# Kernel optimization log

Hardware: AMD Instinct MI355X
Metric: run time of the kernel (lower is better)

Reference implementation:

```python
"""Hybrid YOCO-style decoder trunk: stick-breaking attention layers followed by
multi-head latent attention (MLA) layers that all read one shared compressed K/V,
with a 4-head memory cross-attention head group in every layer and a SwiGLU FFN.

Inputs:
  x         (BATCH, SEQ, D_MODEL) float32   residual stream
  mem       (BATCH, MEM_LEN, D_MODEL) float32 fixed memory tokens
  positions (BATCH, SEQ) int32             absolute positions (rotary key of MLA)
  plus all learned parameters (stacked per layer group).
Output:
  (BATCH, SEQ, D_MODEL) final-RMSNorm-ed residual stream.
"""
import jax, jax.numpy as jnp
from jax import lax


D_MODEL = 2048
BATCH = 16
SEQ = 2048
DEPTH = 4

N_A_LAYERS = DEPTH // 2
N_B_LAYERS = DEPTH - N_A_LAYERS
HEAD_DIM = 128
N_MIX_HEADS = D_MODEL // HEAD_DIM
MEM_HEADS = 4
SB_HEADS = N_MIX_HEADS - MEM_HEADS
MLA_HEADS = N_MIX_HEADS - MEM_HEADS
MLA_NOPE_DIM = 128
MLA_ROPE_DIM = 64
MLA_V_DIM = 128
Q_LORA_RANK = 512
KV_LORA_RANK = 512
MEM_LEN = 256
FFN_HIDDEN = -(-8 * D_MODEL // (3 * 256)) * 256
BLOCK_Q = 128
ROPE_THETA = 10000.0
RMS_EPS = 1e-6

A_IN_WIDTH = 3 * SB_HEADS * HEAD_DIM + MEM_HEADS * HEAD_DIM
B_IN_WIDTH = Q_LORA_RANK + MEM_HEADS * HEAD_DIM
A_OUT_WIDTH = SB_HEADS * HEAD_DIM + MEM_HEADS * HEAD_DIM
B_OUT_WIDTH = MLA_HEADS * MLA_V_DIM + MEM_HEADS * HEAD_DIM


def rmsnorm(x, g):
    x32 = x.astype(jnp.float32)
    y = x32 * lax.rsqrt(jnp.mean(x32 * x32, axis=-1, keepdims=True) + RMS_EPS)
    return y.astype(x.dtype) * g


def rope_tables(positions, dtype):
    half = MLA_ROPE_DIM // 2
    inv_freq = ROPE_THETA ** (-jnp.arange(half, dtype=jnp.float32) / half)
    ang = positions.astype(jnp.float32)[..., None] * inv_freq
    return jnp.cos(ang).astype(dtype), jnp.sin(ang).astype(dtype)


def apply_rope(x, cos, sin):
    half = x.shape[-1] // 2
    x1, x2 = x[..., :half], x[..., half:]
    return jnp.concatenate([x1 * cos - x2 * sin, x2 * cos + x1 * sin], axis=-1)


def to_query_blocks(t):
    b, s, h, d = t.shape
    return t.reshape(b, s // BLOCK_Q, BLOCK_Q, h, d).transpose(1, 0, 3, 2, 4)


def from_query_blocks(t):
    nb, b, h, bq, d = t.shape
    return t.transpose(1, 0, 3, 2, 4).reshape(b, nb * bq, h * d)


def stick_breaking_attention(q, k, v):
    """q, k, v: (B, S, H, D). A[t,s] = beta_ts * prod_{s<j<t} (1 - beta_tj), s < t."""
    seq = q.shape[1]
    scale = q.shape[-1] ** -0.5
    kh = k.transpose(0, 2, 1, 3)
    vh = v.transpose(0, 2, 1, 3)
    key_pos = jnp.arange(seq)
    starts = jnp.arange(seq // BLOCK_Q) * BLOCK_Q

    def one_block(args):
        q_blk, start = args
        z = jnp.einsum("bhqd,bhkd->bhqk", q_blk, kh).astype(jnp.float32) * scale
        query_pos = start + jnp.arange(BLOCK_Q)
        strictly_past = key_pos[None, :] < query_pos[:, None]
        log_keep = jnp.where(strictly_past, -jax.nn.softplus(z), 0.0)
        log_stick = lax.cumsum(log_keep, axis=3, reverse=True) - log_keep
        w = jnp.where(strictly_past, jnp.exp(jax.nn.log_sigmoid(z) + log_stick), 0.0)
        return jnp.einsum("bhqk,bhkd->bhqd", w.astype(vh.dtype), vh)

    out = lax.map(one_block, (to_query_blocks(q), starts))
    return from_query_blocks(out)


def mla_attention(q_nope, q_rope, k_nope, k_rope, v):
    """q_nope (B,S,H,128), q_rope (B,S,H,64), k_nope (B,S,H,128), k_rope (B,S,64), v (B,S,H,128)."""
    seq = q_nope.shape[1]
    scale = (MLA_NOPE_DIM + MLA_ROPE_DIM) ** -0.5
    knh = k_nope.transpose(0, 2, 1, 3)
    vh = v.transpose(0, 2, 1, 3)
    key_pos = jnp.arange(seq)
    starts = jnp.arange(seq // BLOCK_Q) * BLOCK_Q

    def one_block(args):
        qn, qr, start = args
        s = (jnp.einsum("bhqd,bhkd->bhqk", qn, knh)
             + jnp.einsum("bhqr,bkr->bhqk", qr, k_rope)).astype(jnp.float32) * scale
        causal = key_pos[None, :] <= (start + jnp.arange(BLOCK_Q))[:, None]
        p = jax.nn.softmax(jnp.where(causal, s, -jnp.inf), axis=-1)
        return jnp.einsum("bhqk,bhkd->bhqd", p.astype(vh.dtype), vh)

    out = lax.map(one_block, (to_query_blocks(q_nope), to_query_blocks(q_rope), starts))
    return from_query_blocks(out)


def memory_attention(q, k, v):
    """q (B,S,Hm,D); k, v (B,M,Hm,D) -> (B,S,Hm*D). Memory is fixed, so every position may read all of it."""
    b, s, hm, d = q.shape
    sc = jnp.einsum("bshd,bmhd->bhsm", q, k).astype(jnp.float32) * d ** -0.5
    p = jax.nn.softmax(sc, axis=-1)
    o = jnp.einsum("bhsm,bmhd->bshd", p.astype(v.dtype), v)
    return o.reshape(b, s, hm * d)


def swiglu(x, w_gate_up, w_down):
    gate, up = jnp.split(x @ w_gate_up, 2, axis=-1)
    return (jax.nn.silu(gate) * up) @ w_down


def shared_latent_kv(h, kv_norm_g, w_dkv, kv_latent_g, w_ukv, cos, sin):
    """Compressed latent K/V and decoupled rotary key, computed once from the stream after the last A layer."""
    b, s, _ = h.shape
    ckv = rmsnorm(h, kv_norm_g) @ w_dkv
    c_latent = rmsnorm(ckv[..., :KV_LORA_RANK], kv_latent_g)
    k_rope = apply_rope(ckv[..., KV_LORA_RANK:], cos, sin)
    kv = (c_latent @ w_ukv).reshape(b, s, MLA_HEADS, MLA_NOPE_DIM + MLA_V_DIM)
    return kv[..., :MLA_NOPE_DIM], k_rope, kv[..., MLA_NOPE_DIM:]


def setup_inputs(seed: int = 0) -> dict:
    key = jax.random.key(seed)
    ks = jax.random.split(key, 24)

    def dense(k, shape):
        return jax.random.normal(k, shape, jnp.float32) * shape[-2] ** -0.5

    def gain(k, shape):
        return 1.0 + 0.02 * jax.random.normal(k, shape, jnp.float32)

    start = jax.random.randint(ks[2], (BATCH, 1), 0, 4096, dtype=jnp.int32)
    positions = start + jnp.arange(SEQ, dtype=jnp.int32)[None, :]
    return {
        "x": jax.random.normal(ks[0], (BATCH, SEQ, D_MODEL), jnp.float32),
        "mem": jax.random.normal(ks[1], (BATCH, MEM_LEN, D_MODEL), jnp.float32),
        "positions": positions,
        "attn_norm_g": gain(ks[3], (DEPTH, D_MODEL)),
        "ffn_norm_g": gain(ks[4], (DEPTH, D_MODEL)),
        "a_w_in": dense(ks[5], (N_A_LAYERS, D_MODEL, A_IN_WIDTH)),
        "a_w_out": dense(ks[6], (N_A_LAYERS, A_OUT_WIDTH, D_MODEL)),
        "b_w_in": dense(ks[7], (N_B_LAYERS, D_MODEL, B_IN_WIDTH)),
        "b_q_norm_g": gain(ks[8], (N_B_LAYERS, Q_LORA_RANK)),
        "b_w_uq": dense(ks[9], (N_B_LAYERS, Q_LORA_RANK, MLA_HEADS * (MLA_NOPE_DIM + MLA_ROPE_DIM))),
        "b_w_out": dense(ks[10], (N_B_LAYERS, B_OUT_WIDTH, D_MODEL)),
        "mem_norm_g": gain(ks[11], (D_MODEL,)),
        "w_mem_kv": dense(ks[12], (DEPTH, D_MODEL, 2 * MEM_HEADS * HEAD_DIM)),
        "kv_norm_g": gain(ks[13], (D_MODEL,)),
        "w_dkv": dense(ks[14], (D_MODEL, KV_LORA_RANK + MLA_ROPE_DIM)),
        "kv_latent_g": gain(ks[15], (KV_LORA_RANK,)),
        "w_ukv": dense(ks[16], (KV_LORA_RANK, MLA_HEADS * (MLA_NOPE_DIM + MLA_V_DIM))),
        "ffn_w_gu": dense(ks[17], (DEPTH, D_MODEL, 2 * FFN_HIDDEN)),
        "ffn_w_down": dense(ks[18], (DEPTH, FFN_HIDDEN, D_MODEL)),
        "final_norm_g": gain(ks[19], (D_MODEL,)),
    }


def reference(x, mem, positions, attn_norm_g, ffn_norm_g, a_w_in, a_w_out, b_w_in,
              b_q_norm_g, b_w_uq, b_w_out, mem_norm_g, w_mem_kv, kv_norm_g, w_dkv,
              kv_latent_g, w_ukv, ffn_w_gu, ffn_w_down, final_norm_g):
    b, s, _ = x.shape
    cos, sin = rope_tables(positions, x.dtype)
    mem_n = rmsnorm(mem, mem_norm_g)
    sb_w = SB_HEADS * HEAD_DIM
    mq_w = MEM_HEADS * HEAD_DIM
    h = x
    for layer in range(DEPTH):
        if layer == N_A_LAYERS:
            k_nope, k_rope, v_lat = shared_latent_kv(h, kv_norm_g, w_dkv, kv_latent_g, w_ukv, cos, sin)
        xn = rmsnorm(h, attn_norm_g[layer])
        mkv = (mem_n @ w_mem_kv[layer]).reshape(b, MEM_LEN, 2, MEM_HEADS, HEAD_DIM)
        if layer < N_A_LAYERS:
            proj = xn @ a_w_in[layer]
            q = proj[..., :sb_w].reshape(b, s, SB_HEADS, HEAD_DIM)
            k = proj[..., sb_w:2 * sb_w].reshape(b, s, SB_HEADS, HEAD_DIM)
            v = proj[..., 2 * sb_w:3 * sb_w].reshape(b, s, SB_HEADS, HEAD_DIM)
            q_mem = proj[..., 3 * sb_w:].reshape(b, s, MEM_HEADS, HEAD_DIM)
            mix = stick_breaking_attention(q, k, v)
            w_out = a_w_out[layer]
        else:
            i = layer - N_A_LAYERS
            proj = xn @ b_w_in[i]
            c_q = rmsnorm(proj[..., :Q_LORA_RANK], b_q_norm_g[i])
            q_mem = proj[..., Q_LORA_RANK:].reshape(b, s, MEM_HEADS, HEAD_DIM)
            q = (c_q @ b_w_uq[i]).reshape(b, s, MLA_HEADS, MLA_NOPE_DIM + MLA_ROPE_DIM)
            q_rope = apply_rope(q[..., MLA_NOPE_DIM:], cos[:, :, None, :], sin[:, :, None, :])
            mix = mla_attention(q[..., :MLA_NOPE_DIM], q_rope, k_nope, k_rope, v_lat)
            w_out = b_w_out[i]
        mem_out = memory_attention(q_mem, mkv[:, :, 0], mkv[:, :, 1])
        h = h + jnp.concatenate([mix, mem_out], axis=-1) @ w_out
        h = h + swiglu(rmsnorm(h, ffn_norm_g[layer]), ffn_w_gu[layer], ffn_w_down[layer])
    return rmsnorm(h, final_norm_g)
```

## Files before the change

### kernel.hip

```cpp
#include <hip/hip_runtime.h>
#include <cstdio>
#include <cstdint>

#ifndef MK_PER_PHASE
#define MK_PER_PHASE 0
#endif

#ifndef PROBE_ATT
#define PROBE_ATT 1
#endif
#ifndef PROBE_ATT_MAIN
#define PROBE_ATT_MAIN 1
#endif
#ifndef PROBE_ATT_MEM
#define PROBE_ATT_MEM 1
#endif
#ifndef PROBE_GU
#define PROBE_GU 1
#endif
#ifndef PROBE_PRO
#define PROBE_PRO 1
#endif
#ifndef PROBE_EPI
#define PROBE_EPI 1
#endif
#ifndef PROBE_NULL_DN
#define PROBE_NULL_DN 0
#endif
#ifndef PROBE_NULL_OUT
#define PROBE_NULL_OUT 0
#endif
#ifndef PROBE_NULL_AIN
#define PROBE_NULL_AIN 0
#endif
#ifndef PROBE_NULL_B
#define PROBE_NULL_B 0
#endif
#ifndef PROBE_EPI_WHICH
#define PROBE_EPI_WHICH 0
#endif
#ifndef PROBE_SPLIT_GU
#define PROBE_SPLIT_GU 0
#endif
#define LAS __attribute__((address_space(3)))
#define GAS __attribute__((address_space(1)))
typedef unsigned short bf16_t;
typedef short bf16x8 __attribute__((ext_vector_type(8)));
typedef short s16x4 __attribute__((ext_vector_type(4)));
typedef float f32x4 __attribute__((ext_vector_type(4)));
typedef float f32x16 __attribute__((ext_vector_type(16)));
typedef unsigned u32x4 __attribute__((ext_vector_type(4)));
typedef unsigned u32x2 __attribute__((ext_vector_type(2)));

constexpr int BATCH = 16, SEQ = 2048, DM = 2048, M = BATCH * SEQ;
constexpr int NH = 12, HD = 128, MEMH = 4, MEML = 256, MROWS = BATCH * MEML;
constexpr int FFN = 5632;
constexpr int A_IN = 5120, PB_LD = 1792, UQ_N = 2304, UKV_N = 3072, KVLD = 3072;
constexpr float RMS_EPS = 1e-6f;

constexpr size_t MiB = 1u << 20;
constexpr size_t WS_CTL = 0, CTL_ZERO_BYTES = 64 * 1024;
constexpr size_t WS_SS = 1 * MiB;
constexpr size_t WS_SSQ = 5 * MiB;
constexpr size_t WS_SSL = 6 * MiB;
constexpr size_t WS_COS = 7 * MiB;
constexpr size_t WS_SIN = 11 * MiB;
constexpr size_t WS_HB = 16 * MiB;
constexpr size_t WS_KV = 144 * MiB;
constexpr size_t WS_KR = 336 * MiB;
constexpr size_t WS_MEMKV = 340 * MiB;
constexpr size_t WS_MEMN = 372 * MiB;
constexpr size_t WS_BIG = 388 * MiB;
constexpr size_t WS_PROJ = WS_BIG;
constexpr size_t WS_PB = WS_BIG;
constexpr size_t WS_Q = WS_BIG + 112 * MiB;
constexpr size_t WS_MIX = WS_BIG + 320 * MiB;
constexpr size_t WS_HID = WS_BIG;
constexpr size_t WS_W = 836 * MiB;
constexpr size_t W_AIN = WS_W;
constexpr size_t W_AOUT = W_AIN + 40 * MiB;
constexpr size_t W_BIN = W_AOUT + 16 * MiB;
constexpr size_t W_UQ = W_BIN + 14 * MiB;
constexpr size_t W_BOUT = W_UQ + 5 * MiB;
constexpr size_t W_MEMKV = W_BOUT + 16 * MiB;
constexpr size_t W_UKV = W_MEMKV + 16 * MiB;
constexpr size_t W_GU = W_UKV + 3 * MiB;
constexpr size_t W_DN = W_GU + 176 * MiB;
constexpr size_t WS_END = W_DN + 88 * MiB;
static_assert(WS_HID + (size_t)M * FFN * 2 <= WS_W && WS_MIX + (size_t)M * DM * 2 <= WS_W, "ws map");
constexpr int CW_BAR = 4096;

constexpr int RING_BYTES = 131072;
constexpr int LDSCTL_OFF = RING_BYTES, MISC_OFF = LDSCTL_OFF + 320;
constexpr int LDS_BYTES = 155648;

__device__ __forceinline__ unsigned f2bf(float f) { unsigned u = __builtin_bit_cast(unsigned, f); return (u + 0x7fffu + ((u >> 16) & 1u)) >> 16; }
__device__ __forceinline__ unsigned pk2(float lo, float hi) { return f2bf(lo) | (f2bf(hi) << 16); }
__device__ __forceinline__ unsigned cvt_pk_bf16(float lo, float hi) { unsigned r; asm volatile("v_cvt_pk_bf16_f32 %0, %1, %2" : "=v"(r) : "v"(lo), "v"(hi)); return r; }
__device__ __forceinline__ int lane_id() { int l; asm volatile("v_mbcnt_lo_u32_b32 %0, -1, 0\n\tv_mbcnt_hi_u32_b32 %0, -1, %0" : "=v"(l)); return l; }
#define MY_TID(wave_) (((wave_) << 6) | lane_id())
__device__ __forceinline__ float wave_sum(float v) {
#pragma unroll
    for (int o = 1; o < 64; o <<= 1) v += __shfl_xor(v, o);
    return v;
}

namespace pg8 {
constexpr int BM = 256, BK = 64, HALF = 128, HTB = HALF * BK * 2, STAGE_BYTES = 8 * HTB, NXCD = 8, WGM = 4;
__host__ __device__ __forceinline__ int lds_byte(int r, int c) { const int st = (r >> 4) * 2 + (c >> 5), rr = r & 15, cc = c & 31, ob = rr * 64 + cc * 2; return st * 1024 + (ob ^ (((ob >> 9) & 1) << 5)); }
__host__ __device__ __forceinline__ void stage_rc(int b, int& R, int& C) { const int st = b / 1024, sb = b % 1024, swz = sb ^ (((sb >> 9) & 1) << 5); R = (st >> 1) * 16 + swz / 64; C = (st & 1) * 32 + (swz % 64) / 2; }
__host__ __device__ __forceinline__ int perm32(int rho) { const int n = rho >> 4, i = rho & 15; return 8 * (i >> 2) + 4 * n + (i & 3); }

struct Unit { int pm, pn; };
struct Gemm { const bf16_t* A; const bf16_t* Bt; int M, N, K, lda, ldb; };

struct StaticOrder {
    int nM, nN, nwg, G, c;
    struct Pos { int L, gid, rem; };
    __device__ bool step(Pos& p, Unit& u) const {
        p.L += G; if (p.L >= nwg) return false;
        const int nig = WGM * nN; p.rem += G >> 3;
        while (p.rem >= nig) { p.rem -= nig; ++p.gid; }
        u.pm = p.gid * WGM + (p.rem & (WGM - 1)); u.pn = p.rem / WGM; return true;
    }
    __device__ bool first(Pos& p, Unit& u) const {
        p.L = c; if (p.L >= nwg) return false;
        const int wgid = (p.L & 7) * (nwg >> 3) + (p.L >> 3), nig = WGM * nN;
        p.gid = wgid / nig; p.rem = wgid - p.gid * nig;
        u.pm = p.gid * WGM + (p.rem & (WGM - 1)); u.pn = p.rem / WGM; return true;
    }
    __device__ void init(int M_, int N_, int G_, int c_) { nM = M_ / BM; nN = N_ / BM; nwg = nM * nN; G = G_; c = c_; }
    __device__ bool next(int i, Unit& u) const {
        const long L = (long)i * G + c; if (L >= nwg) return false;
        int wgid = (int)L; { const int q = nwg / NXCD, r = nwg % NXCD, xcd = wgid % NXCD, off = wgid / NXCD; wgid = (xcd < r ? xcd * (q + 1) : r * (q + 1) + (xcd - r) * q) + off; }
        const int nig = WGM * nN, gid = wgid / nig, fm = gid * WGM, gsz = (nM - fm) < WGM ? (nM - fm) : WGM;
        u.pm = fm + ((wgid % nig) % gsz); u.pn = (wgid % nig) / gsz; return true;
    }
};

__device__ __forceinline__ const char* uptr(const char* p) {
    const unsigned long long v = (unsigned long long)p;
    const unsigned lo = (unsigned)__builtin_amdgcn_readfirstlane((int)(unsigned)v), hi = (unsigned)__builtin_amdgcn_readfirstlane((int)(unsigned)(v >> 32));
    return (const char*)(((unsigned long long)hi << 32) | lo);
}
template <int OFF> __device__ __forceinline__ f32x4 lds_rd128f(int addr) { f32x4 r; asm volatile("ds_read_b128 %0, %1 offset:%2" : "=&v"(r) : "v"(addr), "i"(OFF) : "memory"); return r; }
template <class Epi>
__device__ __forceinline__ void gemm_phase(LAS unsigned char* lds, const Gemm g, const StaticOrder& S, const Epi& E, const int wave) {
    int tid_ = MY_TID(wave); asm volatile("" : "+v"(tid_));
    const int tid = tid_, wid = __builtin_amdgcn_readfirstlane(tid >> 6), lane = tid & 63, wr = wid >> 2, wc = wid & 3, fr = lane & 15, fq = lane >> 4;
    const int K = g.K, nt = K / BK;
    unsigned voffA[2], voffB[2];
#pragma unroll
    for (int i = 0; i < 2; ++i) { int R, C; stage_rc(tid * 16 + i * 8192, R, C); const int Rb = (R & ~31) + perm32(R & 31);
        voffA[i] = (unsigned)(R * g.lda + C) * 2u; voffB[i] = (unsigned)(Rb * g.ldb + C) * 2u; }
    const size_t kstep = (size_t)(BK * 2);
    const size_t hstepA = (size_t)HALF * g.lda * 2, hstepB = (size_t)HALF * g.ldb * 2;
    const size_t tstepA = 2 * hstepA, tstepB = 2 * hstepB;
    const unsigned ldsw = (unsigned)wid * 1024u;
    const int aoff = lds_byte(wr * 64 + fr, fq * 8), boff = lds_byte(wc * 32 + fr, fq * 8);
#define PG8_SA(b, h) (((b) * 2 + (h)) * HTB)
#define PG8_SB(b, h) ((4 + (b) * 2 + (h)) * HTB)
#define PG8_STAGE(bufoff, gbase, voff) do { const char* gb__ = uptr((const char*)(gbase)); _Pragma("unroll") for (int _i = 0; _i < 2; ++_i) { asm volatile("" : "+v"((voff)[_i])); \
        __builtin_amdgcn_global_load_lds((const unsigned*)(gb__ + (voff)[_i]), (LAS unsigned*)(lds + (bufoff) + ldsw + _i * 8192), 16, 0, 0); } } while (0)
#define PG8_LDA(dst, b, h) do { _Pragma("unroll") for (int m = 0; m < 4; ++m) _Pragma("unroll") for (int k = 0; k < 2; ++k) dst[m][k] = *(const LAS bf16x8*)(lds + PG8_SA(b, h) + aoff + m * 2048 + k * 1024); } while (0)
#define PG8_LDB(dst, b, h) do { _Pragma("unroll") for (int n = 0; n < 2; ++n) _Pragma("unroll") for (int k = 0; k < 2; ++k) dst[n][k] = *(const LAS bf16x8*)(lds + PG8_SB(b, h) + boff + n * 2048 + k * 1024); } while (0)
#define PG8_MMA(ai, bj, At, Bt) do { __builtin_amdgcn_s_setprio(3); _Pragma("unroll") for (int m = 0; m < 4; ++m) _Pragma("unroll") for (int n = 0; n < 2; ++n) _Pragma("unroll") for (int k = 0; k < 2; ++k) \
        acc[ai][bj][m][n] = __builtin_amdgcn_mfma_f32_16x16x32_bf16(Bt[n][k], At[m][k], acc[ai][bj][m][n], 0, 0, 0); __builtin_amdgcn_s_setprio(0); } while (0)
#define PG8_MMAZ(ai, bj, At, Bt) do { __builtin_amdgcn_s_setprio(3); _Pragma("unroll") for (int m = 0; m < 4; ++m) _Pragma("unroll") for (int n = 0; n < 2; ++n) { \
        acc[ai][bj][m][n] = __builtin_amdgcn_mfma_f32_16x16x32_bf16(Bt[n][0], At[m][0], (f32x4){0.f, 0.f, 0.f, 0.f}, 0, 0, 0); \
        acc[ai][bj][m][n] = __builtin_amdgcn_mfma_f32_16x16x32_bf16(Bt[n][1], At[m][1], acc[ai][bj][m][n], 0, 0, 0); } __builtin_amdgcn_s_setprio(0); } while (0)
#define PG8_WAIT_V(n) asm volatile("s_waitcnt vmcnt(" #n ")" ::: "memory")
#define PG8_WAIT_L(n) asm volatile("s_waitcnt lgkmcnt(" #n ")" ::: "memory")
#define PG8_BAR __builtin_amdgcn_s_barrier()
#define PG8_SCHED __builtin_amdgcn_sched_barrier(0)
    Unit cur, nxt; int ui = 0;
    const bool incr = ((S.nwg | S.G) & 7) == 0 && (S.nM % WGM) == 0;
    StaticOrder::Pos pos;
    if (incr) { if (!S.first(pos, cur)) return; } else if (!S.next(0, cur)) return;
    constexpr int RS_LDS = LDSCTL_OFF + 8192;
#define PG8_RS_DMA(pm_, par_) do { if constexpr (Epi::RSTD) { unsigned vo__ = (unsigned)tid * 16u; asm volatile("" : "+v"(vo__)); \
        __builtin_amdgcn_global_load_lds((const unsigned*)((const char*)E.rs_src() + (size_t)(pm_) * 8192 + vo__), (LAS unsigned*)(lds + RS_LDS + (par_) * 8192 + ldsw), 16, 0, 0); } } while (0)
    PG8_RS_DMA(cur.pm, 0);
    f32x4 acc[2][2][4][2];
    bf16x8 At[4][2], B0[2][2], B1[2][2];
    const char* cA = (const char*)g.A + (size_t)cur.pm * tstepA; const char* cB = (const char*)g.Bt + (size_t)cur.pn * tstepB;
    PG8_STAGE(PG8_SB(0, 0), cB, voffB); PG8_STAGE(PG8_SB(0, 1), cB + hstepB, voffB); PG8_STAGE(PG8_SA(0, 0), cA, voffA); PG8_STAGE(PG8_SA(0, 1), cA + hstepA, voffA);
    if (wr == 1) PG8_BAR;
    PG8_WAIT_V(2); PG8_BAR;
    PG8_STAGE(PG8_SB(1, 0), cB + kstep, voffB); PG8_STAGE(PG8_SA(1, 0), cA + kstep, voffA); PG8_STAGE(PG8_SB(1, 1), cB + hstepB + kstep, voffB);
    PG8_WAIT_V(6); PG8_BAR;
    for (;;) {
        const bool has_next = incr ? S.step(pos, nxt) : S.next(ui + 1, nxt);
        const char* nA = has_next ? (const char*)g.A + (size_t)nxt.pm * tstepA : cA; const char* nB = has_next ? (const char*)g.Bt + (size_t)nxt.pn * tstepB : cB;
#define PG8_ITER(MMA0_) do { \
            const bool last = (t == nt - 2); \
            const char* a1 = cA + (size_t)(t + 1) * kstep; \
            const char* a2 = last ? nA : cA + (size_t)(t + 2) * kstep; const char* b2 = last ? nB : cB + (size_t)(t + 2) * kstep; \
            const char* a3 = a2 + kstep; const char* b3 = b2 + kstep; \
            PG8_LDB(B0, 0, 0); PG8_LDB(B1, 0, 1); PG8_SCHED; PG8_LDA(At, 0, 0); PG8_STAGE(PG8_SA(1, 1), a1 + hstepA, voffA); \
            PG8_WAIT_V(8); PG8_WAIT_L(0); PG8_BAR; MMA0_(0, 0, At, B0); MMA0_(0, 1, At, B1); PG8_BAR; PG8_SCHED; \
            PG8_LDA(At, 0, 1); PG8_STAGE(PG8_SB(0, 0), b2, voffB); PG8_STAGE(PG8_SB(0, 1), b2 + hstepB, voffB); PG8_STAGE(PG8_SA(0, 0), a2, voffA); \
            PG8_WAIT_V(8); PG8_WAIT_L(0); PG8_BAR; MMA0_(1, 0, At, B0); MMA0_(1, 1, At, B1); PG8_BAR; PG8_SCHED; \
            PG8_LDB(B0, 1, 0); PG8_LDB(B1, 1, 1); PG8_SCHED; PG8_LDA(At, 1, 0); PG8_STAGE(PG8_SA(0, 1), a2 + hstepA, voffA); \
            PG8_WAIT_V(8); PG8_WAIT_L(0); PG8_BAR; PG8_MMA(0, 0, At, B0); PG8_MMA(0, 1, At, B1); PG8_BAR; PG8_SCHED; \
            PG8_LDA(At, 1, 1); PG8_STAGE(PG8_SB(1, 0), b3, voffB); PG8_STAGE(PG8_SB(1, 1), b3 + hstepB, voffB); PG8_STAGE(PG8_SA(1, 0), a3, voffA); \
            PG8_WAIT_V(8); PG8_WAIT_L(0); PG8_BAR; PG8_MMA(1, 0, At, B0); PG8_MMA(1, 1, At, B1); PG8_BAR; PG8_SCHED; } while (0)
        { const int t = 0; PG8_ITER(PG8_MMAZ); }
        for (int t = 2; t < nt; t += 2) PG8_ITER(PG8_MMA);
#undef PG8_ITER
        if (Epi::ALIGN && wr == 0) PG8_BAR;
        { int tz = MY_TID(wave); asm volatile("" : "+v"(tz));
          const int wid2 = tz >> 6, lane2 = tz & 63;
          if constexpr (Epi::RSTD) {
              float rs[8];
              { const int ra = (int)(uintptr_t)lds + RS_LDS + (ui & 1) * 8192 + ((wid2 >> 2) * 64 + (lane2 & 15)) * 32;
                f32x4 sa[8], sb[8];
#define PG8_RS_RD(k, OFF) sa[k] = lds_rd128f<(OFF) * 32>(ra); sb[k] = lds_rd128f<(OFF) * 32 + 16>(ra)
                PG8_RS_RD(0, 0); PG8_RS_RD(1, 16); PG8_RS_RD(2, 32); PG8_RS_RD(3, 48); PG8_RS_RD(4, 128); PG8_RS_RD(5, 144); PG8_RS_RD(6, 160); PG8_RS_RD(7, 176);
#undef PG8_RS_RD
                asm volatile("s_waitcnt lgkmcnt(0)" : "+v"(sa[0]), "+v"(sa[1]), "+v"(sa[2]), "+v"(sa[3]), "+v"(sa[4]), "+v"(sa[5]), "+v"(sa[6]), "+v"(sa[7]),
                                                        "+v"(sb[0]), "+v"(sb[1]), "+v"(sb[2]), "+v"(sb[3]), "+v"(sb[4]), "+v"(sb[5]), "+v"(sb[6]), "+v"(sb[7]) :: "memory");
#pragma unroll
                for (int k = 0; k < 8; ++k) { const float s = ((sa[k].x + sa[k].y) + (sa[k].z + sa[k].w)) + ((sb[k].x + sb[k].y) + (sb[k].z + sb[k].w)); rs[k] = __builtin_amdgcn_rsqf(s * Epi::INV_N + RMS_EPS); } }
              E.run_rs(acc, cur, wid2 >> 2, wid2 & 3, lane2 & 15, lane2 >> 4, rs);
              if (has_next) PG8_RS_DMA(nxt.pm, (ui + 1) & 1);
          }
          else E(acc, cur, wid2 >> 2, wid2 & 3, lane2 & 15, lane2 >> 4);
          if (Epi::PROBE2 && PROBE_EPI > 1) { asm volatile("" : "+v"(tz)); const int wid3 = tz >> 6, lane3 = tz & 63; E.second(acc, cur, wid3 >> 2, wid3 & 3, lane3 & 15, lane3 >> 4); } }
        if (!has_next) break;
        cur = nxt; cA = nA; cB = nB; ++ui;
        if (Epi::ALIGN && wr == 1) PG8_BAR;
    }
    if (!Epi::ALIGN && wr == 0) PG8_BAR;
    PG8_WAIT_V(0);
    PG8_BAR;
#undef PG8_RS_DMA
#undef PG8_SA
#undef PG8_SB
#undef PG8_STAGE
#undef PG8_LDA
#undef PG8_LDB
#undef PG8_MMA
#undef PG8_MMAZ
#undef PG8_WAIT_V
#undef PG8_WAIT_L
#undef PG8_BAR
#undef PG8_SCHED
}
}

__device__ __forceinline__ float rsq(float x) { return __builtin_amdgcn_rsqf(x); }
constexpr float QS128 = 0.08838834764831845f * 1.4426950408889634f;
constexpr float QS192 = 0.07216878364870322f * 1.4426950408889634f;
__device__ __forceinline__ void rstd8_8(const float* ss, int row0, float inv_n, float (&rs)[8]) {
#pragma unroll
    for (int h = 0; h < 2; ++h) {
        f32x4 a[4], b[4];
#pragma unroll
        for (int i = 0; i < 4; ++i) { const f32x4* p = (const f32x4*)(ss + (size_t)(row0 + h * 128 + i * 16) * 8); a[i] = p[0]; b[i] = p[1]; }
#pragma unroll
        for (int i = 0; i < 4; ++i) { const float s = ((a[i].x + a[i].y) + (a[i].z + a[i].w)) + ((b[i].x + b[i].y) + (b[i].z + b[i].w)); rs[h * 4 + i] = rsq(s * inv_n + RMS_EPS); }
        asm volatile("" : "+v"(rs[h * 4 + 0]), "+v"(rs[h * 4 + 1]), "+v"(rs[h * 4 + 2]), "+v"(rs[h * 4 + 3]));
    }
}
__device__ __forceinline__ void rs_issue(const float* ss, int row0, int h, f32x4 (&a)[4], f32x4 (&b)[4]) {
#pragma unroll
    for (int i = 0; i < 4; ++i) { const f32x4* p = (const f32x4*)(ss + (size_t)(row0 + h * 128 + i * 16) * 8); a[i] = p[0]; b[i] = p[1]; }
}
__device__ __forceinline__ void rs_finish(const f32x4 (&a)[4], const f32x4 (&b)[4], float inv_n, float* rs) {
#pragma unroll
    for (int i = 0; i < 4; ++i) { const float s = ((a[i].x + a[i].y) + (a[i].z + a[i].w)) + ((b[i].x + b[i].y) + (b[i].z + b[i].w)); rs[i] = rsq(s * inv_n + RMS_EPS); }
}
__device__ __forceinline__ u32x4 pack8(const f32x4 v0, const f32x4 v1) {
    u32x4 w; w.x = cvt_pk_bf16(v0[0], v0[1]); w.y = cvt_pk_bf16(v0[2], v0[3]); w.z = cvt_pk_bf16(v1[0], v1[1]); w.w = cvt_pk_bf16(v1[2], v1[3]); return w;
}
__device__ __forceinline__ float sq4(const f32x4 v) { return (v[0] * v[0] + v[1] * v[1]) + (v[2] * v[2] + v[3] * v[3]); }

template <int SRC> struct EpiScaleBf16 {
    static constexpr bool PROBE2 = (PROBE_EPI_WHICH == 1) && (SRC == 1), PREFETCH = false, RSTD = (SRC != 0), ALIGN = false;
    static constexpr float INV_N = (SRC == 1) ? 1.0f / 2048.0f : 1.0f / 512.0f;
    bf16_t* O; int ldc; const float* ss;
    __device__ __forceinline__ const float* rs_src() const { return ss; }
    __device__ __forceinline__ void run_rs(const f32x4 (&acc)[2][2][4][2], const pg8::Unit& u, int wr, int wc, int fr, int fq, const float (&rs)[8]) const { store(acc, u, wr, wc, fr, fq, rs, 0); store(acc, u, wr, wc, fr, fq, rs, 1); }
    __device__ __forceinline__ void rs_first(const pg8::Unit& u, int wr, int fr, float (&rs)[8]) const { rstd8_8(ss, u.pm * 256 + wr * 64 + fr, INV_N, rs); }
    __device__ __forceinline__ void second(const f32x4 (&acc)[2][2][4][2], const pg8::Unit& u, int wr, int wc, int fr, int fq) const { float rs[8]; rs_first(u, wr, fr, rs); store(acc, u, wr, wc, fr, fq, rs, 0); store(acc, u, wr, wc, fr, fq, rs, 1); }
    __device__ __forceinline__ void store(const f32x4 (&acc)[2][2][4][2], const pg8::Unit& u, int wr, int wc, int fr, int fq, const float (&rs)[8], const int ai) const {
        const int row0 = u.pm * 256 + wr * 64 + fr, col0 = u.pn * 256 + wc * 32 + 8 * fq;
        const float qs = (SRC == 1 && (u.pn < 6 || u.pn >= 18)) ? QS128 : 1.0f;
#pragma unroll
        for (int m = 0; m < 4; ++m) { bf16_t* rowp = O + (size_t)(row0 + ai * 128 + m * 16) * ldc + col0; const float s = SRC ? rs[ai * 4 + m] * qs : 1.0f;
#pragma unroll
            for (int bj = 0; bj < 2; ++bj) *(u32x4*)(rowp + bj * 128) = pack8(acc[ai][bj][m][0] * s, acc[ai][bj][m][1] * s); }
    }
    __device__ __forceinline__ void operator()(const f32x4 (&acc)[2][2][4][2], const pg8::Unit& u, int wr, int wc, int fr, int fq) const {
        float rs[8]; if (SRC) rs_first(u, wr, fr, rs); store(acc, u, wr, wc, fr, fq, rs, 0); store(acc, u, wr, wc, fr, fq, rs, 1);
    }
    __device__ __forceinline__ void run(const f32x4 (&acc)[2][2][4][2], const pg8::Unit& u, int wr, int wc, int fr, int fq, const float (&rs)[8], bool has_next, const pg8::Unit& nx, float (&rsn)[8]) const {
        const int nrow0 = nx.pm * 256 + wr * 64 + fr;
        f32x4 na[4], nb[4];
        if (has_next) rs_issue(ss, nrow0, 0, na, nb);
        store(acc, u, wr, wc, fr, fq, rs, 0);
        if (has_next) { rs_finish(na, nb, INV_N, &rsn[0]); asm volatile("" : "+v"(rsn[0]), "+v"(rsn[1]), "+v"(rsn[2]), "+v"(rsn[3])); rs_issue(ss, nrow0, 1, na, nb); }
        store(acc, u, wr, wc, fr, fq, rs, 1);
        if (has_next) { rs_finish(na, nb, INV_N, &rsn[4]); asm volatile("" : "+v"(rsn[4]), "+v"(rsn[5]), "+v"(rsn[6]), "+v"(rsn[7])); }
    }
};
__device__ __forceinline__ f32x4 bf2f_lo(const u32x4 w) { return (f32x4){__uint_as_float(w.x << 16), __uint_as_float(w.x & 0xffff0000u), __uint_as_float(w.y << 16), __uint_as_float(w.y & 0xffff0000u)}; }
__device__ __forceinline__ f32x4 bf2f_hi(const u32x4 w) { return (f32x4){__uint_as_float(w.z << 16), __uint_as_float(w.z & 0xffff0000u), __uint_as_float(w.w << 16), __uint_as_float(w.w & 0xffff0000u)}; }
template <bool INF32, bool OUTF32> struct EpiResid {
    static constexpr bool PROBE2 = (PROBE_EPI_WHICH == 2) && !INF32 && !OUTF32, PREFETCH = false, RSTD = false, ALIGN = true;
    const float* hin; float* hout; bf16_t* hb; float* ss; LAS float* red;
    __device__ __forceinline__ void operator()(const f32x4 (&acc)[2][2][4][2], const pg8::Unit& u, int wr, int wc, int fr, int fq) const { run(acc, u, wr, wc, fr, fq, 1.0f); }
    __device__ __forceinline__ void second(const f32x4 (&acc)[2][2][4][2], const pg8::Unit& u, int wr, int wc, int fr, int fq) const { run(acc, u, wr, wc, fr, fq, 0.0f); }
    __device__ __forceinline__ void run(const f32x4 (&acc)[2][2][4][2], const pg8::Unit& u, int wr, int wc, int fr, int fq, const float sc) const {
        const int row0 = u.pm * 256 + wr * 64 + fr, col0 = u.pn * 256 + wc * 32 + 8 * fq;
        constexpr int NB = INF32 ? 2 : 1, AB = 2 / NB;
#pragma unroll
        for (int b = 0; b < NB; ++b) {
            u32x4 hw[AB][4][2]; f32x4 ha[AB][4][2], hc[AB][4][2];
#pragma unroll
            for (int a2 = 0; a2 < AB; ++a2)
#pragma unroll
                for (int m = 0; m < 4; ++m)
#pragma unroll
                    for (int bj = 0; bj < 2; ++bj) { const int ai = b * AB + a2; const size_t off = (size_t)(row0 + ai * 128 + m * 16) * DM + col0 + bj * 128;
                        if (INF32) { ha[a2][m][bj] = *(const f32x4*)(hin + off); hc[a2][m][bj] = *(const f32x4*)(hin + off + 4); }
                        else hw[a2][m][bj] = *(const u32x4*)(hb + off); }
#pragma unroll
            for (int a2 = 0; a2 < AB; ++a2) { const int ai = b * AB + a2;
#pragma unroll
                for (int m = 0; m < 4; ++m) { const int row = row0 + ai * 128 + m * 16; const size_t off = (size_t)row * DM + col0; float q = 0.f;
#pragma unroll
                    for (int bj = 0; bj < 2; ++bj) {
                        const f32x4 r0 = INF32 ? ha[a2][m][bj] : bf2f_lo(hw[a2][m][bj]), r1 = INF32 ? hc[a2][m][bj] : bf2f_hi(hw[a2][m][bj]);
                        const f32x4 v0 = PROBE2 ? r0 + acc[ai][bj][m][0] * sc : r0 + acc[ai][bj][m][0], v1 = PROBE2 ? r1 + acc[ai][bj][m][1] * sc : r1 + acc[ai][bj][m][1];
                        if (OUTF32) { *(f32x4*)(hout + off + bj * 128) = v0; *(f32x4*)(hout + off + bj * 128 + 4) = v1; }
                        else *(u32x4*)(hb + off + bj * 128) = pack8(v0, v1);
                        q += sq4(v0) + sq4(v1); }
                    q += __shfl_xor(q, 16); q += __shfl_xor(q, 32);
                    if (fq == 0) red[(ai * 128 + wr * 64 + m * 16 + fr) * 4 + wc] = q; }
            }
        }
        asm volatile("s_waitcnt lgkmcnt(0)" ::: "memory"); __builtin_amdgcn_s_barrier(); asm volatile("" ::: "memory");
        int tz = ((wr * 4 + wc) << 6) | (fq * 16 + fr); asm volatile("" : "+v"(tz));
        if (tz < 256) { const f32x4 r = *(const LAS f32x4*)(red + tz * 4); ss[(size_t)(u.pm * 256 + tz) * 8 + u.pn] = (r.x + r.y) + (r.z + r.w); }
    }
};
struct EpiSwiglu {
    static constexpr bool PROBE2 = (PROBE_EPI_WHICH == 0), PREFETCH = false, RSTD = true, ALIGN = false;
    static constexpr float INV_N = 1.0f / 2048.0f;
    bf16_t* H; const float* ss; int coloff;
    __device__ __forceinline__ const float* rs_src() const { return ss; }
    __device__ __forceinline__ void run_rs(const f32x4 (&acc)[2][2][4][2], const pg8::Unit& u, int wr, int wc, int fr, int fq, const float (&rs)[8]) const { half(acc, u, wr, wc, fr, fq, rs, 0); half(acc, u, wr, wc, fr, fq, rs, 1); }
    __device__ __forceinline__ void rs_first(const pg8::Unit& u, int wr, int fr, float (&rs)[8]) const { rstd8_8(ss, u.pm * 256 + wr * 64 + fr, 1.0f / 2048.0f, rs); }
    __device__ __forceinline__ void second(const f32x4 (&acc)[2][2][4][2], const pg8::Unit& u, int wr, int wc, int fr, int fq) const { float rs[8]; rs_first(u, wr, fr, rs); half(acc, u, wr, wc, fr, fq, rs, 0); half(acc, u, wr, wc, fr, fq, rs, 1); }
    __device__ __forceinline__ void operator()(const f32x4 (&acc)[2][2][4][2], const pg8::Unit& u, int wr, int wc, int fr, int fq) const { second(acc, u, wr, wc, fr, fq); }
    __device__ __forceinline__ void half(const f32x4 (&acc)[2][2][4][2], const pg8::Unit& u, int wr, int wc, int fr, int fq, const float (&rs)[8], const int ai) const {
        const int row0 = u.pm * 256 + wr * 64 + fr, col0 = coloff + u.pn * 128 + wc * 32 + 8 * fq;
#pragma unroll
        for (int m = 0; m < 4; ++m) { const float s = rs[ai * 4 + m], sn = s * -1.4426950408889634f, s2 = s * s; f32x4 o[2];
#pragma unroll
            for (int n = 0; n < 2; ++n) { const f32x4 g = acc[ai][0][m][n]; const f32x4 t = g * sn; const f32x4 gu = g * acc[ai][1][m][n]; f32x4 r;
#pragma unroll
                for (int j = 0; j < 4; ++j) r[j] = __builtin_amdgcn_rcpf(1.0f + __builtin_amdgcn_exp2f(t[j]));
                o[n] = gu * (r * s2); }
            __builtin_nontemporal_store(pack8(o[0], o[1]), (u32x4*)(H + (size_t)(row0 + ai * 128 + m * 16) * FFN + col0)); }
    }
    __device__ __forceinline__ void run(const f32x4 (&acc)[2][2][4][2], const pg8::Unit& u, int wr, int wc, int fr, int fq, const float (&rs)[8], bool has_next, const pg8::Unit& nx, float (&rsn)[8]) const {
        const int nrow0 = nx.pm * 256 + wr * 64 + fr;
        f32x4 na[4], nb[4];
        if (has_next) rs_issue(ss, nrow0, 0, na, nb);
        half(acc, u, wr, wc, fr, fq, rs, 0);
        if (has_next) { rs_finish(na, nb, 1.0f / 2048.0f, &rsn[0]); asm volatile("" : "+v"(rsn[0]), "+v"(rsn[1]), "+v"(rsn[2]), "+v"(rsn[3])); rs_issue(ss, nrow0, 1, na, nb); }
        half(acc, u, wr, wc, fr, fq, rs, 1);
        if (has_next) { rs_finish(na, nb, 1.0f / 2048.0f, &rsn[4]); asm volatile("" : "+v"(rsn[4]), "+v"(rsn[5]), "+v"(rsn[6]), "+v"(rsn[7])); }
    }
};
struct EpiNull {
    static constexpr bool PROBE2 = false, PREFETCH = false, RSTD = false, ALIGN = true;
    __device__ __forceinline__ void second(const f32x4 (&acc)[2][2][4][2], const pg8::Unit& u, int wr, int wc, int fr, int fq) const {}
    float* sink;
    __device__ __forceinline__ void operator()(const f32x4 (&acc)[2][2][4][2], const pg8::Unit& u, int wr, int wc, int fr, int fq) const {
        f32x4 s = (f32x4){0.f, 0.f, 0.f, 0.f};
#pragma unroll
        for (int ai = 0; ai < 2; ++ai)
#pragma unroll
            for (int bj = 0; bj < 2; ++bj)
#pragma unroll
                for (int m = 0; m < 4; ++m) { s += acc[ai][bj][m][0]; s += acc[ai][bj][m][1]; }
        const float t = (s.x + s.y) + (s.z + s.w);
        if (t != t) sink[0] = t;
    }
};
__device__ __forceinline__ void rope4(f32x4& x1, f32x4& x2, const float* cosT, const float* sinT, int row, int i0) {
    const f32x4 c = *(const f32x4*)(cosT + (size_t)row * 32 + i0), s = *(const f32x4*)(sinT + (size_t)row * 32 + i0);
    const f32x4 o1 = x1 * c - x2 * s, o2 = x2 * c + x1 * s; x1 = o1; x2 = o2;
}
struct EpiBIn {
    static constexpr bool PROBE2 = false, PREFETCH = false, RSTD = true, ALIGN = false;
    static constexpr float INV_N = 1.0f / 2048.0f;
    __device__ __forceinline__ void second(const f32x4 (&acc)[2][2][4][2], const pg8::Unit& u, int wr, int wc, int fr, int fq) const {}
    bf16_t* pb; bf16_t* kr; const float* ss; float* ssq; float* ssl; const float* cosT; const float* sinT;
    __device__ __forceinline__ const float* rs_src() const { return ss; }
    __device__ __forceinline__ void run_rs(const f32x4 (&acc)[2][2][4][2], const pg8::Unit& u, int wr, int wc, int fr, int fq, const float (&rs)[8]) const {
        const int row0 = u.pm * 256 + wr * 64 + fr, col0 = u.pn * 256 + wc * 32 + 8 * fq, pn = u.pn;
        if (pn < 6) {
            const bool want = (pn < 2) || (pn >= 4); float* sqp = (pn < 2) ? ssq : ssl; const int slot = (pn & 1) * 4 + wc;
#pragma unroll
            for (int ai = 0; ai < 2; ++ai)
#pragma unroll
                for (int m = 0; m < 4; ++m) { const int row = row0 + ai * 128 + m * 16; const float s = rs[ai * 4 + m] * (want ? 1.0f : QS128); float q = 0.f;
#pragma unroll
                    for (int bj = 0; bj < 2; ++bj) { const f32x4 v0 = acc[ai][bj][m][0] * s, v1 = acc[ai][bj][m][1] * s;
                        *(u32x4*)(pb + (size_t)row * PB_LD + col0 + bj * 128) = pack8(v0, v1); q += sq4(v0) + sq4(v1); }
                    q += __shfl_xor(q, 16); q += __shfl_xor(q, 32);
                    if (want && fq == 0) sqp[(size_t)row * 8 + slot] = q; }
        } else if (wc < 2) {
            const int i0 = 4 * (4 * wc + fq);
#pragma unroll
            for (int ai = 0; ai < 2; ++ai)
#pragma unroll
                for (int m = 0; m < 4; ++m) { const int row = row0 + ai * 128 + m * 16; const float s = rs[ai * 4 + m];
                    f32x4 x1 = acc[ai][0][m][0] * s, x2 = acc[ai][0][m][1] * s; rope4(x1, x2, cosT, sinT, row, i0);
                    *(u32x4*)(kr + (size_t)row * 64 + wc * 32 + 8 * fq) = pack8(x1, x2); }
        }
    }
};
struct EpiUq {
    static constexpr bool PROBE2 = false, PREFETCH = false, RSTD = true, ALIGN = true;
    static constexpr float INV_N = 1.0f / 512.0f;
    __device__ __forceinline__ void second(const f32x4 (&acc)[2][2][4][2], const pg8::Unit& u, int wr, int wc, int fr, int fq) const {}
    bf16_t* q; const float* ssq; const float* cosT; const float* sinT;
    __device__ __forceinline__ const float* rs_src() const { return ssq; }
    __device__ __forceinline__ void run_rs(const f32x4 (&acc)[2][2][4][2], const pg8::Unit& u, int wr, int wc, int fr, int fq, const float (&rs)[8]) const {
        const int row0 = u.pm * 256 + wr * 64 + fr, col0 = u.pn * 256 + wc * 32 + 8 * fq;
        const int i0 = 4 * (4 * (wc & 1) + fq);
#pragma unroll
        for (int ai = 0; ai < 2; ++ai)
#pragma unroll
            for (int m = 0; m < 4; ++m) { const int row = row0 + ai * 128 + m * 16; const float s = rs[ai * 4 + m] * QS192;
#pragma unroll
                for (int bj = 0; bj < 2; ++bj) { f32x4 v0 = acc[ai][bj][m][0] * s, v1 = acc[ai][bj][m][1] * s;
                    const int gb = 4 * u.pn + 2 * bj + (wc >> 1);
                    if (gb % 3 == 2) rope4(v0, v1, cosT, sinT, row, i0);
                    *(u32x4*)(q + (size_t)row * UQ_N + col0 + bj * 128) = pack8(v0, v1); } }
    }
};

namespace att {
__device__ __forceinline__ int crow(int r, int hi) { return (r & 3) + 8 * (r >> 2) + 4 * hi; }
__device__ __forceinline__ int key2slot(int k) { const int hi = k >> 5, h = (k >> 4) & 1, r = k & 15; return 32 * h + (r & 3) + 8 * (r >> 2) + 4 * hi; }
__device__ __forceinline__ int slot2key(int s) { const int h = s >> 5, rho = s & 31, hi = (rho >> 2) & 1, r = (rho & 3) | ((rho >> 3) << 2); return 32 * hi + 16 * h + r; }
__device__ __forceinline__ int v_st(int k, int c) { const int kk = (k & ~0xC) | ((k & 4) << 1) | ((k & 8) >> 1); return ((kk >> 3) * 4 + (c >> 5)) * 512 + ((kk & 7) * 32 + (c & 31)) * 2; }
__device__ __forceinline__ int v_rd_base(int lane) { return ((lane & 3) << 3) | (((lane >> 2) & 3) << 6) | (((lane >> 4) & 1) << 5) | (((lane >> 5) & 1) << 8); }
constexpr int v_rd_off(int d0, int ks, int half) { return d0 * 512 + ks * 4096 + half * 2048; }
template <int OFF> __device__ __forceinline__ bf16x8 lds_rd128(int addr) { bf16x8 r; asm volatile("ds_read_b128 %0, %1 offset:%2" : "=&v"(r) : "v"(addr), "i"(OFF) : "memory"); return r; }
__device__ __forceinline__ float lds_rd32(int addr) { float r; asm volatile("ds_read_b32 %0, %1" : "=&v"(r) : "v"(addr) : "memory"); return r; }
__device__ __forceinline__ unsigned lds_rd32u(int addr) { unsigned r; asm volatile("ds_read_b32 %0, %1" : "=&v"(r) : "v"(addr) : "memory"); return r; }
__device__ __forceinline__ void lds_wr32(int addr, float v) { asm volatile("ds_write_b32 %0, %1" :: "v"(addr), "v"(v) : "memory"); }
__device__ __forceinline__ void lds_wr32u(int addr, unsigned v) { asm volatile("ds_write_b32 %0, %1" :: "v"(addr), "v"(v) : "memory"); }
#define ATT_LGKM0() asm volatile("s_waitcnt lgkmcnt(0)" ::: "memory")
template <int OFF> __device__ __forceinline__ s16x4 tr_read(int vb) {
    s16x4 r; asm volatile("ds_read_b64_tr_b16 %0, %1 offset:%2" : "=&v"(r) : "v"(vb), "i"(OFF) : "memory"); return r;
}
struct VFrag { s16x4 l0, h0, l1, h1, l2, h2, l3, h3; };
template <int D0> __device__ __forceinline__ void pv_issue(VFrag& f, int vb) {
    f.l0 = tr_read<v_rd_off(D0, 0, 0)>(vb); f.h0 = tr_read<v_rd_off(D0, 0, 1)>(vb); f.l1 = tr_read<v_rd_off(D0, 1, 0)>(vb); f.h1 = tr_read<v_rd_off(D0, 1, 1)>(vb);
    f.l2 = tr_read<v_rd_off(D0, 2, 0)>(vb); f.h2 = tr_read<v_rd_off(D0, 2, 1)>(vb); f.l3 = tr_read<v_rd_off(D0, 3, 0)>(vb); f.h3 = tr_read<v_rd_off(D0, 3, 1)>(vb);
}
template <int N> __device__ __forceinline__ void pv_wait(VFrag& f) {
    asm volatile("s_waitcnt lgkmcnt(%8)" : "+v"(f.l0), "+v"(f.h0), "+v"(f.l1), "+v"(f.h1), "+v"(f.l2), "+v"(f.h2), "+v"(f.l3), "+v"(f.h3) : "i"(N) : "memory");
    __builtin_amdgcn_sched_barrier(0);
}
__device__ __forceinline__ void pv_mma(f32x16& od, const VFrag& f, bf16x8 pb0, bf16x8 pb1, bf16x8 pb2, bf16x8 pb3) {
#define ATT_PK(L, H) (bf16x8){L[0], L[1], L[2], L[3], H[0], H[1], H[2], H[3]}
    od = __builtin_amdgcn_mfma_f32_32x32x16_bf16(ATT_PK(f.l0, f.h0), pb0, od, 0, 0, 0);
    od = __builtin_amdgcn_mfma_f32_32x32x16_bf16(ATT_PK(f.l1, f.h1), pb1, od, 0, 0, 0);
    od = __builtin_amdgcn_mfma_f32_32x32x16_bf16(ATT_PK(f.l2, f.h2), pb2, od, 0, 0, 0);
    od = __builtin_amdgcn_mfma_f32_32x32x16_bf16(ATT_PK(f.l3, f.h3), pb3, od, 0, 0, 0);
#undef ATT_PK
    __builtin_amdgcn_sched_barrier(0);
}
__device__ __forceinline__ void pv_tile(f32x16 (&o)[4], int vb, bf16x8 pa0, bf16x8 pa1, bf16x8 pa2, bf16x8 pa3) {
    VFrag x, y;
    pv_issue<0>(x, vb); pv_issue<1>(y, vb);
    pv_wait<8>(x); pv_mma(o[0], x, pa0, pa1, pa2, pa3); pv_issue<2>(x, vb);
    pv_wait<8>(y); pv_mma(o[1], y, pa0, pa1, pa2, pa3); pv_issue<3>(y, vb);
    pv_wait<8>(x); pv_mma(o[2], x, pa0, pa1, pa2, pa3);
    pv_wait<0>(y); pv_mma(o[3], y, pa0, pa1, pa2, pa3);
}
__device__ __forceinline__ float sum16(const f32x16& p) {
    float a, b;
    asm volatile("s_nop 0\n\t"
                 "v_add_f32 %0, %2, %3\n\tv_add_f32 %1, %4, %5\n\t"
                 "v_add_f32 %0, %0, %6\n\tv_add_f32 %1, %1, %7\n\t"
                 "v_add_f32 %0, %0, %8\n\tv_add_f32 %1, %1, %9\n\t"
                 "v_add_f32 %0, %0, %10\n\tv_add_f32 %1, %1, %11\n\t"
                 "v_add_f32 %0, %0, %12\n\tv_add_f32 %1, %1, %13\n\t"
                 "v_add_f32 %0, %0, %14\n\tv_add_f32 %1, %1, %15\n\t"
                 "v_add_f32 %0, %0, %16\n\tv_add_f32 %1, %1, %17"
                 : "=&v"(a), "=&v"(b)
                 : "v"(p[0]), "v"(p[1]), "v"(p[2]), "v"(p[3]), "v"(p[4]), "v"(p[5]), "v"(p[6]), "v"(p[7]),
                   "v"(p[8]), "v"(p[9]), "v"(p[10]), "v"(p[11]), "v"(p[12]), "v"(p[13]), "v"(p[14]), "v"(p[15]));
    return a + b;
}
__device__ __forceinline__ void add1_16(f32x16& p) {
    float e0 = p[0], e1 = p[1], e2 = p[2], e3 = p[3], e4 = p[4], e5 = p[5], e6 = p[6], e7 = p[7], e8 = p[8], e9 = p[9], e10 = p[10], e11 = p[11], e12 = p[12], e13 = p[13], e14 = p[14], e15 = p[15];
    asm volatile("s_nop 0\n\t"
                 "v_add_f32 %0, 1.0, %0\n\tv_add_f32 %1, 1.0, %1\n\tv_add_f32 %2, 1.0, %2\n\tv_add_f32 %3, 1.0, %3\n\t"
                 "v_add_f32 %4, 1.0, %4\n\tv_add_f32 %5, 1.0, %5\n\tv_add_f32 %6, 1.0, %6\n\tv_add_f32 %7, 1.0, %7\n\t"
                 "v_add_f32 %8, 1.0, %8\n\tv_add_f32 %9, 1.0, %9\n\tv_add_f32 %10, 1.0, %10\n\tv_add_f32 %11, 1.0, %11\n\t"
                 "v_add_f32 %12, 1.0, %12\n\tv_add_f32 %13, 1.0, %13\n\tv_add_f32 %14, 1.0, %14\n\tv_add_f32 %15, 1.0, %15"
// ... 641 lines not shown
```

Before: 11.36 ms.

## Single-buffer row-stat LDS slot, always align wave groups, issue both prologue stages upfront

The per-row RMS statistics prefetch now uses one LDS slot instead of a double-buffered pair, with an added barrier after the stats are read so the next DMA cannot overwrite them early. This frees 8 KiB and lowers the LDS budget. The ALIGN flag is dropped and every epilogue type now uses the wave-group alignment barriers. The GEMM prologue issues both k-stages before the first wait, cutting one barrier round-trip. In exchange, epilogues that previously skipped it now pay an extra barrier per tile.

```diff
diff --git a/kernel.hip b/kernel.hip
--- a/kernel.hip
+++ b/kernel.hip
@@ -92,7 +92,7 @@
 
 constexpr int RING_BYTES = 131072;
 constexpr int LDSCTL_OFF = RING_BYTES, MISC_OFF = LDSCTL_OFF + 320;
-constexpr int LDS_BYTES = 155648;
+constexpr int LDS_BYTES = 147456;
 
 __device__ __forceinline__ unsigned f2bf(float f) { unsigned u = __builtin_bit_cast(unsigned, f); return (u + 0x7fffu + ((u >> 16) & 1u)) >> 16; }
 __device__ __forceinline__ unsigned pk2(float lo, float hi) { return f2bf(lo) | (f2bf(hi) << 16); }
@@ -178,17 +178,17 @@
     StaticOrder::Pos pos;
     if (incr) { if (!S.first(pos, cur)) return; } else if (!S.next(0, cur)) return;
     constexpr int RS_LDS = LDSCTL_OFF + 8192;
-#define PG8_RS_DMA(pm_, par_) do { if constexpr (Epi::RSTD) { unsigned vo__ = (unsigned)tid * 16u; asm volatile("" : "+v"(vo__)); \
-        __builtin_amdgcn_global_load_lds((const unsigned*)((const char*)E.rs_src() + (size_t)(pm_) * 8192 + vo__), (LAS unsigned*)(lds + RS_LDS + (par_) * 8192 + ldsw), 16, 0, 0); } } while (0)
-    PG8_RS_DMA(cur.pm, 0);
+#define PG8_RS_DMA(pm_) do { if constexpr (Epi::RSTD) { unsigned vo__ = (unsigned)tid * 16u; asm volatile("" : "+v"(vo__)); \
+        __builtin_amdgcn_global_load_lds((const unsigned*)((const char*)E.rs_src() + (size_t)(pm_) * 8192 + vo__), (LAS unsigned*)(lds + RS_LDS + ldsw), 16, 0, 0); } } while (0)
+    PG8_RS_DMA(cur.pm);
     f32x4 acc[2][2][4][2];
     bf16x8 At[4][2], B0[2][2], B1[2][2];
     const char* cA = (const char*)g.A + (size_t)cur.pm * tstepA; const char* cB = (const char*)g.Bt + (size_t)cur.pn * tstepB;
     PG8_STAGE(PG8_SB(0, 0), cB, voffB); PG8_STAGE(PG8_SB(0, 1), cB + hstepB, voffB); PG8_STAGE(PG8_SA(0, 0), cA, voffA); PG8_STAGE(PG8_SA(0, 1), cA + hstepA, voffA);
+    PG8_STAGE(PG8_SB(1, 0), cB + kstep, voffB); PG8_STAGE(PG8_SA(1, 0), cA + kstep, voffA); PG8_STAGE(PG8_SB(1, 1), cB + hstepB + kstep, voffB);
+    PG8_WAIT_V(6);
     if (wr == 1) PG8_BAR;
-    PG8_WAIT_V(2); PG8_BAR;
-    PG8_STAGE(PG8_SB(1, 0), cB + kstep, voffB); PG8_STAGE(PG8_SA(1, 0), cA + kstep, voffA); PG8_STAGE(PG8_SB(1, 1), cB + hstepB + kstep, voffB);
-    PG8_WAIT_V(6); PG8_BAR;
+    PG8_BAR;
     for (;;) {
         const bool has_next = incr ? S.step(pos, nxt) : S.next(ui + 1, nxt);
         const char* nA = has_next ? (const char*)g.A + (size_t)nxt.pm * tstepA : cA; const char* nB = has_next ? (const char*)g.Bt + (size_t)nxt.pn * tstepB : cB;
@@ -208,12 +208,12 @@
         { const int t = 0; PG8_ITER(PG8_MMAZ); }
         for (int t = 2; t < nt; t += 2) PG8_ITER(PG8_MMA);
 #undef PG8_ITER
-        if (Epi::ALIGN && wr == 0) PG8_BAR;
+        if (wr == 0) PG8_BAR;
         { int tz = MY_TID(wave); asm volatile("" : "+v"(tz));
           const int wid2 = tz >> 6, lane2 = tz & 63;
           if constexpr (Epi::RSTD) {
               float rs[8];
-              { const int ra = (int)(uintptr_t)lds + RS_LDS + (ui & 1) * 8192 + ((wid2 >> 2) * 64 + (lane2 & 15)) * 32;
+              { const int ra = (int)(uintptr_t)lds + RS_LDS + ((wid2 >> 2) * 64 + (lane2 & 15)) * 32;
                 f32x4 sa[8], sb[8];
 #define PG8_RS_RD(k, OFF) sa[k] = lds_rd128f<(OFF) * 32>(ra); sb[k] = lds_rd128f<(OFF) * 32 + 16>(ra)
                 PG8_RS_RD(0, 0); PG8_RS_RD(1, 16); PG8_RS_RD(2, 32); PG8_RS_RD(3, 48); PG8_RS_RD(4, 128); PG8_RS_RD(5, 144); PG8_RS_RD(6, 160); PG8_RS_RD(7, 176);
@@ -222,16 +222,16 @@
                                                         "+v"(sb[0]), "+v"(sb[1]), "+v"(sb[2]), "+v"(sb[3]), "+v"(sb[4]), "+v"(sb[5]), "+v"(sb[6]), "+v"(sb[7]) :: "memory");
 #pragma unroll
                 for (int k = 0; k < 8; ++k) { const float s = ((sa[k].x + sa[k].y) + (sa[k].z + sa[k].w)) + ((sb[k].x + sb[k].y) + (sb[k].z + sb[k].w)); rs[k] = __builtin_amdgcn_rsqf(s * Epi::INV_N + RMS_EPS); } }
+              PG8_BAR;
               E.run_rs(acc, cur, wid2 >> 2, wid2 & 3, lane2 & 15, lane2 >> 4, rs);
-              if (has_next) PG8_RS_DMA(nxt.pm, (ui + 1) & 1);
+              if (has_next) PG8_RS_DMA(nxt.pm);
           }
           else E(acc, cur, wid2 >> 2, wid2 & 3, lane2 & 15, lane2 >> 4);
           if (Epi::PROBE2 && PROBE_EPI > 1) { asm volatile("" : "+v"(tz)); const int wid3 = tz >> 6, lane3 = tz & 63; E.second(acc, cur, wid3 >> 2, wid3 & 3, lane3 & 15, lane3 >> 4); } }
         if (!has_next) break;
         cur = nxt; cA = nA; cB = nB; ++ui;
-        if (Epi::ALIGN && wr == 1) PG8_BAR;
-    }
-    if (!Epi::ALIGN && wr == 0) PG8_BAR;
+        if (wr == 1) PG8_BAR;
+    }
     PG8_WAIT_V(0);
     PG8_BAR;
 #undef PG8_RS_DMA
@@ -277,7 +277,7 @@
 __device__ __forceinline__ float sq4(const f32x4 v) { return (v[0] * v[0] + v[1] * v[1]) + (v[2] * v[2] + v[3] * v[3]); }
 
 template <int SRC> struct EpiScaleBf16 {
-    static constexpr bool PROBE2 = (PROBE_EPI_WHICH == 1) && (SRC == 1), PREFETCH = false, RSTD = (SRC != 0), ALIGN = false;
+    static constexpr bool PROBE2 = (PROBE_EPI_WHICH == 1) && (SRC == 1), PREFETCH = false, RSTD = (SRC != 0);
     static constexpr float INV_N = (SRC == 1) ? 1.0f / 2048.0f : 1.0f / 512.0f;
     bf16_t* O; int ldc; const float* ss;
     __device__ __forceinline__ const float* rs_src() const { return ss; }
@@ -308,7 +308,7 @@
 __device__ __forceinline__ f32x4 bf2f_lo(const u32x4 w) { return (f32x4){__uint_as_float(w.x << 16), __uint_as_float(w.x & 0xffff0000u), __uint_as_float(w.y << 16), __uint_as_float(w.y & 0xffff0000u)}; }
 __device__ __forceinline__ f32x4 bf2f_hi(const u32x4 w) { return (f32x4){__uint_as_float(w.z << 16), __uint_as_float(w.z & 0xffff0000u), __uint_as_float(w.w << 16), __uint_as_float(w.w & 0xffff0000u)}; }
 template <bool INF32, bool OUTF32> struct EpiResid {
-    static constexpr bool PROBE2 = (PROBE_EPI_WHICH == 2) && !INF32 && !OUTF32, PREFETCH = false, RSTD = false, ALIGN = true;
+    static constexpr bool PROBE2 = (PROBE_EPI_WHICH == 2) && !INF32 && !OUTF32, PREFETCH = false, RSTD = false;
     const float* hin; float* hout; bf16_t* hb; float* ss; LAS float* red;
     __device__ __forceinline__ void operator()(const f32x4 (&acc)[2][2][4][2], const pg8::Unit& u, int wr, int wc, int fr, int fq) const { run(acc, u, wr, wc, fr, fq, 1.0f); }
     __device__ __forceinline__ void second(const f32x4 (&acc)[2][2][4][2], const pg8::Unit& u, int wr, int wc, int fr, int fq) const { run(acc, u, wr, wc, fr, fq, 0.0f); }
@@ -347,7 +347,7 @@
     }
 };
 struct EpiSwiglu {
-    static constexpr bool PROBE2 = (PROBE_EPI_WHICH == 0), PREFETCH = false, RSTD = true, ALIGN = false;
+    static constexpr bool PROBE2 = (PROBE_EPI_WHICH == 0), PREFETCH = false, RSTD = true;
     static constexpr float INV_N = 1.0f / 2048.0f;
     bf16_t* H; const float* ss; int coloff;
     __device__ __forceinline__ const float* rs_src() const { return ss; }
@@ -377,7 +377,7 @@
     }
 };
 struct EpiNull {
-    static constexpr bool PROBE2 = false, PREFETCH = false, RSTD = false, ALIGN = true;
+    static constexpr bool PROBE2 = false, PREFETCH = false, RSTD = false;
     __device__ __forceinline__ void second(const f32x4 (&acc)[2][2][4][2], const pg8::Unit& u, int wr, int wc, int fr, int fq) const {}
     float* sink;
     __device__ __forceinline__ void operator()(const f32x4 (&acc)[2][2][4][2], const pg8::Unit& u, int wr, int wc, int fr, int fq) const {
@@ -397,7 +397,7 @@
     const f32x4 o1 = x1 * c - x2 * s, o2 = x2 * c + x1 * s; x1 = o1; x2 = o2;
 }
 struct EpiBIn {
-    static constexpr bool PROBE2 = false, PREFETCH = false, RSTD = true, ALIGN = false;
+    static constexpr bool PROBE2 = false, PREFETCH = false, RSTD = true;
     static constexpr float INV_N = 1.0f / 2048.0f;
     __device__ __forceinline__ void second(const f32x4 (&acc)[2][2][4][2], const pg8::Unit& u, int wr, int wc, int fr, int fq) const {}
     bf16_t* pb; bf16_t* kr; const float* ss; float* ssq; float* ssl; const float* cosT; const float* sinT;
@@ -427,7 +427,7 @@
     }
 };
 struct EpiUq {
-    static constexpr bool PROBE2 = false, PREFETCH = false, RSTD = true, ALIGN = true;
+    static constexpr bool PROBE2 = false, PREFETCH = false, RSTD = true;
     static constexpr float INV_N = 1.0f / 512.0f;
     __device__ __forceinline__ void second(const f32x4 (&acc)[2][2][4][2], const pg8::Unit& u, int wr, int wc, int fr, int fq) const {}
     bf16_t* q; const float* ssq; const float* cosT; const float* sinT;
```

Measured after the change: 11.34 ms. No clear change (-0.1%).
